# Kernel optimization log

Hardware: AMD Instinct MI355X
Metric: run time of the kernel (lower is better)

The kernel has to match this reference:

```python
"""Bidirectional hybrid encoder trunk: DEPTH post-norm (DeepNorm) layers.

Each layer:
  x <- LN1(alpha*x + 0.5*SwiGLU_1(x))            macaron half-step FFN
  x <- LN2(alpha*x + W_out[GLA | DilAttn | Conv](x @ W_in))
  x <- LN3(alpha*x + 0.5*SwiGLU_2(x))            macaron half-step FFN
The mixing width D_MIX = D_MODEL is split into three parallel head groups that
read the same normalised stream through ONE combined input projection W_in and
are concatenated into ONE output projection W_out:
  GLA   (768 ch): bidirectional gated linear attention, chunked, low-rank gates
  DIL   (768 ch): LongNet dilated sliding-window softmax attention with ALiBi
  CONV  (512 ch): Conformer conv module (GLU -> depthwise conv 31 -> LN -> swish)
Inputs: x (BATCH, SEQ, D_MODEL) float32 plus per-layer weights stacked on a
leading DEPTH axis. Output: (BATCH, SEQ, D_MODEL).
"""
import jax
import jax.numpy as jnp
from jax import lax
import numpy as np

D_MODEL = 2048
BATCH = 2
SEQ = 4096
DEPTH = 4

D_MIX = D_MODEL
GLA_HEADS = 4
GLA_DV = 3 * D_MIX // 8
GLA_DK = GLA_DV // 2
GLA_HD_K = GLA_DK // GLA_HEADS
GLA_HD_V = GLA_DV // GLA_HEADS
GLA_RANK = 16
GLA_TAU = 16.0
GLA_CHUNK = 64
DIL_HEADS = 6
DIL_HD = 128
DIL_DIM = DIL_HEADS * DIL_HD
DIL_BRANCHES = ((128, 1), (512, 4), (2048, 16))
DIL_QBLOCK = 128
CONV_C = D_MIX - GLA_DV - DIL_DIM
CONV_K = 31
D_FF = 5504
IN_SIZES = (GLA_DK, GLA_DK, GLA_DV, GLA_RANK, GLA_RANK, GLA_DV,
            DIL_DIM, DIL_DIM, DIL_DIM, 2 * CONV_C)
N_IN = sum(IN_SIZES)
DEEPNORM_ALPHA = (2.0 * DEPTH) ** 0.25
DEEPNORM_BETA = (8.0 * DEPTH) ** -0.25
LN_EPS = 1e-5


def layer_norm(x, g, b):
    xf = x.astype(jnp.float32)
    mu = jnp.mean(xf, axis=-1, keepdims=True)
    var = jnp.mean(jnp.square(xf - mu), axis=-1, keepdims=True)
    return ((xf - mu) * lax.rsqrt(var + LN_EPS) * g + b).astype(x.dtype)


def swiglu(h, w_gate, w_up, w_down):
    return (jax.nn.silu(h @ w_gate) * (h @ w_up)) @ w_down


def gla_scan(q, k, v, log_a):
    '''One direction of chunked GLA.
    q, k, log_a: (B,T,H,K); v: (B,T,H,V).  S_t = diag(a_t) S_{t-1} + k_t^T v_t,
    o_t = q_t S_t.  Returns (B,T,H,V) float32.'''
    B, T, H, K = q.shape
    V = v.shape[-1]
    C = GLA_CHUNK
    N = T // C
    qc = q.astype(jnp.float32).reshape(B, N, C, H, K)
    kc = k.astype(jnp.float32).reshape(B, N, C, H, K)
    vc = v.astype(jnp.float32).reshape(B, N, C, H, V)
    b = jnp.cumsum(log_a.reshape(B, N, C, H, K), axis=2)
    b_end = b[:, :, -1]
    q_dec = qc * jnp.exp(b)
    k_inv = kc * jnp.exp(-b)
    k_end = kc * jnp.exp(b_end[:, :, None] - b)
    causal = jnp.tril(jnp.ones((C, C), dtype=bool))
    att = jnp.einsum('bnchk,bnshk->bnhcs', q_dec, k_inv)
    att = jnp.where(causal, att, 0.0)
    o_intra = jnp.einsum('bnhcs,bnshv->bnchv', att, vc)
    u = jnp.einsum('bnshk,bnshv->bnhkv', k_end, vc)

    def step(S, xs):
        dec, un = xs
        return dec[..., None] * S + un, S

    S0 = jnp.zeros((B, H, K, V), jnp.float32)
    _, S_prev = lax.scan(step, S0, (jnp.exp(b_end).transpose(1, 0, 2, 3),
                                    u.transpose(1, 0, 2, 3, 4)))
    S_prev = S_prev.transpose(1, 0, 2, 3, 4)
    o_inter = jnp.einsum('bnchk,bnhkv->bnchv', q_dec, S_prev)
    return (o_intra + o_inter).reshape(B, T, H, V)


def dilated_attention(q, k, v):
    '''LongNet mixture of dilated centred windows with ALiBi, keys gathered by stride.
    q, k, v: (B,T,H,E). Each branch (w, d) attends to offsets d*j, |d*j| <= w/2.
    Branch outputs are merged weighted by their softmax denominators.'''
    B, T, H, E = q.shape
    offs = np.stack([d * np.arange(-((w // 2) // d), (w // 2) // d + 1)
                     for (w, d) in DIL_BRANCHES])
    slopes = 2.0 ** (-8.0 * np.arange(1, H + 1) / H)
    alibi = jnp.asarray(-slopes[:, None, None] * np.abs(offs)[None], jnp.float32)
    offs_j = jnp.asarray(offs, jnp.int32)
    scale = E ** -0.5

    def block(i):
        t0 = i * DIL_QBLOCK
        qb = lax.dynamic_slice_in_dim(q, t0, DIL_QBLOCK, axis=1)
        pos = t0 + jnp.arange(DIL_QBLOCK)[:, None, None] + offs_j[None]
        valid = (pos >= 0) & (pos < T)
        pc = jnp.clip(pos, 0, T - 1)
        kg = jnp.take(k, pc, axis=1)
        vg = jnp.take(v, pc, axis=1)
        s = jnp.einsum('bqhe,bqnjhe->bhqnj', qb, kg,
                       preferred_element_type=jnp.float32) * scale + alibi[:, None]
        s = jnp.where(valid[None, None], s, -1e30)
        m = jnp.max(s, axis=-1, keepdims=True)
        p = jnp.exp(s - m)
        z = jnp.sum(p, axis=-1, keepdims=True)
        o = jnp.einsum('bhqnj,bqnjhe->bqnhe', p / z, vg.astype(jnp.float32))
        lse = (m + jnp.log(z))[..., 0]
        wts = jax.nn.softmax(lse, axis=-1)
        return jnp.einsum('bhqn,bqnhe->bqhe', wts, o)

    out = lax.map(block, jnp.arange(T // DIL_QBLOCK))
    return out.transpose(1, 0, 2, 3, 4).reshape(B, T, H, E)


def hybrid_mixer(h, w_in, dec_w_f, dec_b_f, dec_w_b, dec_b_b, gla_norm_g,
                 conv_w, conv_b, conv_ln_g, conv_ln_b, w_out):
    B, T, _ = h.shape
    proj = h @ w_in
    idx = [int(c) for c in np.cumsum(IN_SIZES)[:-1]]
    gq, gk, gv, rf, rb, gg, dq, dk, dv, cv = jnp.split(proj, idx, axis=-1)

    q = gq.reshape(B, T, GLA_HEADS, GLA_HD_K) * (GLA_HD_K ** -0.5)
    k = gk.reshape(B, T, GLA_HEADS, GLA_HD_K)
    v = gv.reshape(B, T, GLA_HEADS, GLA_HD_V)
    la_f = (jax.nn.log_sigmoid((rf @ dec_w_f + dec_b_f).astype(jnp.float32)) / GLA_TAU
            ).reshape(B, T, GLA_HEADS, GLA_HD_K)
    la_b = (jax.nn.log_sigmoid((rb @ dec_w_b + dec_b_b).astype(jnp.float32)) / GLA_TAU
            ).reshape(B, T, GLA_HEADS, GLA_HD_K)
    o_f = gla_scan(q, k, v, la_f)
    o_b = jnp.flip(gla_scan(jnp.flip(q, 1), jnp.flip(k, 1), jnp.flip(v, 1),
                            jnp.flip(la_b, 1)), 1)
    o = o_f + o_b
    o = o * lax.rsqrt(jnp.mean(jnp.square(o), axis=-1, keepdims=True) + LN_EPS)
    o = o.reshape(B, T, GLA_DV) * gla_norm_g
    gla_out = (o * jax.nn.silu(gg.astype(jnp.float32))).astype(h.dtype)

    dil_out = dilated_attention(dq.reshape(B, T, DIL_HEADS, DIL_HD),
                                dk.reshape(B, T, DIL_HEADS, DIL_HD),
                                dv.reshape(B, T, DIL_HEADS, DIL_HD))
    dil_out = dil_out.reshape(B, T, DIL_DIM).astype(h.dtype)

    c_val, c_gate = jnp.split(cv, 2, axis=-1)
    u = c_val * jax.nn.sigmoid(c_gate)
    y = lax.conv_general_dilated(u, conv_w[:, None, :], window_strides=(1,),
                                 padding=[(CONV_K // 2, CONV_K // 2)],
                                 dimension_numbers=('NWC', 'WIO', 'NWC'),
                                 feature_group_count=CONV_C) + conv_b
    conv_out = jax.nn.silu(layer_norm(y, conv_ln_g, conv_ln_b))

    cat = jnp.concatenate([gla_out, dil_out, conv_out], axis=-1)
    return cat @ w_out


def setup_inputs(seed: int = 0) -> dict:
    key = jax.random.key(seed)
    ks = jax.random.split(key, 32)
    L, D, F = DEPTH, D_MODEL, D_FF

    def nrm(k, shape, scale):
        return jax.random.normal(k, shape, jnp.float32) * scale

    return {
        'x': nrm(ks[0], (BATCH, SEQ, D), 1.0),
        'ffn1_w_gate': nrm(ks[1], (L, D, F), D ** -0.5),
        'ffn1_w_up': nrm(ks[2], (L, D, F), D ** -0.5),
        'ffn1_w_down': nrm(ks[3], (L, F, D), DEEPNORM_BETA * F ** -0.5),
        'ln1_g': 1.0 + nrm(ks[4], (L, D), 0.02),
        'ln1_b': nrm(ks[5], (L, D), 0.02),
        'w_in': nrm(ks[6], (L, D, N_IN), D ** -0.5),
        'gla_decay_w_fwd': nrm(ks[7], (L, GLA_RANK, GLA_DK), GLA_RANK ** -0.5),
        'gla_decay_b_fwd': nrm(ks[8], (L, GLA_DK), 0.1),
        'gla_decay_w_bwd': nrm(ks[9], (L, GLA_RANK, GLA_DK), GLA_RANK ** -0.5),
        'gla_decay_b_bwd': nrm(ks[10], (L, GLA_DK), 0.1),
        'gla_norm_g': 1.0 + nrm(ks[11], (L, GLA_DV), 0.02),
        'conv_w': nrm(ks[12], (L, CONV_K, CONV_C), CONV_K ** -0.5),
        'conv_b': nrm(ks[13], (L, CONV_C), 0.02),
        'conv_ln_g': 1.0 + nrm(ks[14], (L, CONV_C), 0.02),
        'conv_ln_b': nrm(ks[15], (L, CONV_C), 0.02),
        'w_out': nrm(ks[16], (L, D_MIX, D), DEEPNORM_BETA * D_MIX ** -0.5),
        'ln2_g': 1.0 + nrm(ks[17], (L, D), 0.02),
        'ln2_b': nrm(ks[18], (L, D), 0.02),
        'ffn2_w_gate': nrm(ks[19], (L, D, F), D ** -0.5),
        'ffn2_w_up': nrm(ks[20], (L, D, F), D ** -0.5),
        'ffn2_w_down': nrm(ks[21], (L, F, D), DEEPNORM_BETA * F ** -0.5),
        'ln3_g': 1.0 + nrm(ks[22], (L, D), 0.02),
        'ln3_b': nrm(ks[23], (L, D), 0.02),
    }


def reference(x, ffn1_w_gate, ffn1_w_up, ffn1_w_down, ln1_g, ln1_b, w_in,
              gla_decay_w_fwd, gla_decay_b_fwd, gla_decay_w_bwd, gla_decay_b_bwd,
              gla_norm_g, conv_w, conv_b, conv_ln_g, conv_ln_b, w_out, ln2_g, ln2_b,
              ffn2_w_gate, ffn2_w_up, ffn2_w_down, ln3_g, ln3_b):
    for l in range(DEPTH):
        x = layer_norm(DEEPNORM_ALPHA * x
                       + 0.5 * swiglu(x, ffn1_w_gate[l], ffn1_w_up[l], ffn1_w_down[l]),
                       ln1_g[l], ln1_b[l])
        mix = hybrid_mixer(x, w_in[l], gla_decay_w_fwd[l], gla_decay_b_fwd[l],
                           gla_decay_w_bwd[l], gla_decay_b_bwd[l], gla_norm_g[l],
                           conv_w[l], conv_b[l], conv_ln_g[l], conv_ln_b[l], w_out[l])
        x = layer_norm(DEEPNORM_ALPHA * x + mix, ln2_g[l], ln2_b[l])
        x = layer_norm(DEEPNORM_ALPHA * x
                       + 0.5 * swiglu(x, ffn2_w_gate[l], ffn2_w_up[l], ffn2_w_down[l]),
                       ln3_g[l], ln3_b[l])
    return x
```

## Files before the change

kernel.hip:

```cpp
#include <hip/hip_runtime.h>
#include <cstdio>
#include <cstdint>
namespace pg8 {
#define PG8_LAS __attribute__((address_space(3)))
typedef unsigned short bf16_t;
typedef short bf16x8 __attribute__((ext_vector_type(8)));
typedef float f32x4 __attribute__((ext_vector_type(4)));
typedef unsigned u32x4 __attribute__((ext_vector_type(4)));
constexpr int BM = 256, BK = 64, HALF = 128, HTB = HALF * BK * 2  , STAGE_BYTES = 8 * HTB, NXCD = 8, WGM = 8;

__host__ __device__ __forceinline__ int lds_byte(int r, int c) { const int st = (r >> 4) * 2 + (c >> 5), rr = r & 15, cc = c & 31, ob = rr * 64 + cc * 2; return st * 1024 + (ob ^ (((ob >> 9) & 1) << 5)); }
__host__ __device__ __forceinline__ void stage_rc(int b, int& R, int& C) { const int st = b / 1024, sb = b % 1024, swz = sb ^ (((sb >> 9) & 1) << 5); R = (st >> 1) * 16 + swz / 64; C = (st & 1) * 32 + (swz % 64) / 2; }
__host__ __device__ __forceinline__ int perm32(int rho) { const int n = rho >> 4, i = rho & 15; return 8 * (i >> 2) + 4 * n + (i & 3); }

struct Unit { int pm, pn; };
struct Gemm { const bf16_t* A; const bf16_t* Bt; int M, N, K; };

struct StaticOrder {
    int nM, nN, nwg, G, c;
    __host__ __device__ void init(int M, int N, int G_, int c_) { nM = M / BM; nN = N / BM; nwg = nM * nN; G = G_; c = c_; }
    __host__ __device__ bool next(int i, Unit& u) const {
        const long L = (long)i * G + c; if (L >= nwg) return false;
        int wgid = (int)L; { const int q = nwg / NXCD, r = nwg % NXCD, xcd = wgid % NXCD, off = wgid / NXCD; wgid = (xcd < r ? xcd * (q + 1) : r * (q + 1) + (xcd - r) * q) + off; }
        const int nig = WGM * nN, gid = wgid / nig, fm = gid * WGM, gsz = (nM - fm) < WGM ? (nM - fm) : WGM;
// ... 265 lines not shown
    }
    nloc = mine > 0u ? mine : 1u; nx = cnt > 0u ? cnt : 1u;
}

__device__ __forceinline__ void xcd_barrier(const XcdBarrier& b) {
    asm volatile("s_waitcnt vmcnt(0)" ::: "memory");
    __syncthreads();
    if (threadIdx.x == 0) {
        unsigned* bar = b.bar;
        __builtin_amdgcn_s_waitcnt(0);
        unsigned nloc = b.st[0], nx = b.st[1];
        if (nloc == 0u) { xcd_barrier_complete(bar, b.x, nloc, nx); b.st[0] = nloc; b.st[1] = nx; }
        const unsigned old = xb_add(&bar[XB_XSUB(b.x)], 1u);
        const unsigned gen = old / nloc;
        if (old + 1u == (gen + 1u) * nloc) {
            __builtin_amdgcn_fence(__ATOMIC_RELEASE, "agent");
            asm volatile("s_waitcnt vmcnt(0)" ::: "memory");
            const unsigned og = xb_add(&bar[XB_TOP], 1u);
            const unsigned tg = og / nx;
            if (og + 1u == (tg + 1u) * nx) xb_add(&bar[XB_TOPGEN], 1u);
            else XB_SPIN(xb_ld(&bar[XB_TOPGEN]) == tg, bar);
            __builtin_amdgcn_fence(__ATOMIC_ACQUIRE, "agent");
            xb_add(&bar[XB_XGEN(b.x)], 1u);
            asm volatile("s_waitcnt vmcnt(0)" ::: "memory");
        } else {
            XB_SPIN(xb_ld(&bar[XB_XGEN(b.x)]) == gen, bar);
            __builtin_amdgcn_fence(__ATOMIC_ACQUIRE, "agent");
            asm volatile("s_waitcnt vmcnt(0)" ::: "memory");
        }
    }
    __syncthreads();
}
__device__ __forceinline__ void tr_item(const float* W, int N, bf16* WT, int K, int k0, int n0, int drow0, LAS float* scr, int lane) {
#pragma unroll 8
    for (int i = 0; i < 32; ++i) { const int kk = 2 * i + (lane >> 5); scr[kk * 33 + (lane & 31)] = W[(size_t)(k0 + kk) * N + n0 + (lane & 31)]; }
    LDS_WAIT(); asm volatile("" ::: "memory");
    const int c = lane & 7;
#pragma unroll
    for (int j = 0; j < 4; ++j) { const int n = (lane >> 3) + 8 * j; const LAS float* s = scr + (8 * c) * 33 + n;
        v4u o; o.x = pk2(s[0 * 33], s[1 * 33]); o.y = pk2(s[2 * 33], s[3 * 33]); o.z = pk2(s[4 * 33], s[5 * 33]); o.w = pk2(s[6 * 33], s[7 * 33]);
        *(GAS v4u*)(WT + (size_t)(drow0 + n) * K + k0 + 8 * c) = o; }
    LDS_WAIT(); asm volatile("" ::: "memory");
}
struct LayerW { const float *g1, *u1, *d1, *win, *wout, *g2, *u2, *d2; };
__device__ __forceinline__ void convert_phase(const LayerW& w, unsigned char* wsw, LAS unsigned char* lds, int bid, int G, int wave, int lane, int tid) {
    LAS float* scr = (LAS float*)(lds + wave * 16384);
    const int gw = bid * NWAVES + wave, NGW = G * NWAVES;
    constexpr int I_GU = (D / 64) * (FF / 32), I_DN = (FF / 64) * (D / 32), I_IN = (D / 64) * (NIN / 32), I_OUT = (D / 64) * (D / 32);
    constexpr int NITEMS = 6 * I_GU + I_IN + I_OUT; static_assert(I_GU == I_DN, "items");
    bf16* WGU1 = (bf16*)(wsw + WO_GU1); bf16* WD1 = (bf16*)(wsw + WO_D1); bf16* WIN = (bf16*)(wsw + WO_IN); bf16* WOUT = (bf16*)(wsw + WO_OUT); bf16* WGU2 = (bf16*)(wsw + WO_GU2); bf16* WD2 = (bf16*)(wsw + WO_D2);
    for (int it = gw; it < NITEMS; it += NGW) {
        int r = it;
        if (r < 4 * I_GU) {
            const int which = r / I_GU; r -= which * I_GU; const int nblk = FF / 32, kb = r / nblk, nb = r % nblk, n0 = 32 * nb;
            const float* W = which == 0 ? w.g1 : which == 1 ? w.u1 : which == 2 ? w.g2 : w.u2;
            tr_item(W, FF, which < 2 ? WGU1 : WGU2, D, 64 * kb, n0, 256 * (n0 / 128) + 128 * (which & 1) + (n0 % 128), scr, lane); continue; }
        r -= 4 * I_GU;
        if (r < 2 * I_DN) { const int which = r / I_DN; r -= which * I_DN; const int nblk = D / 32, kb = r / nblk, nb = r % nblk;
            tr_item(which ? w.d2 : w.d1, D, which ? WD2 : WD1, FF, 64 * kb, 32 * nb, 32 * nb, scr, lane); continue; }
        r -= 2 * I_DN;
        if (r < I_IN) { const int nblk = NIN / 32, kb = r / nblk, nb = r % nblk, n0 = 32 * nb;
            const int drow = n0 < 1536 ? n0 : (n0 == 1536 ? PC_RF : n0 - 32);
            tr_item(w.win, NIN, WIN, D, 64 * kb, n0, drow, scr, lane); continue; }
        r -= I_IN;
        { const int nblk = D / 32, kb = r / nblk, nb = r % nblk; tr_item(w.wout, D, WOUT, D, 64 * kb, 32 * nb, 32 * nb, scr, lane); }
    }
    { GAS v4u* p = (GAS v4u*)(WIN + (size_t)NIN * D); const int n16 = (NINP - NIN) * D / 8; const v4u z = {0u, 0u, 0u, 0u};
      for (int i = bid * NTHR + tid; i < n16; i += G * NTHR) p[i] = z; }
// ... 43 lines not shown
    for (int jj = 0; jj <= 128; ++jj) {
        const int kr = qi + jj, i = i0 - 64 + kr;
        const LAS bf16* kp = Ks + kr * DIL_PITCH + e * 16; const v4u a = *(const LAS v4u*)kp, c = *(const LAS v4u*)(kp + 8);
        float dot = q[0] * bflo(a.x) + q[1] * bfhi(a.x) + q[2] * bflo(a.y) + q[3] * bfhi(a.y) + q[4] * bflo(a.z) + q[5] * bfhi(a.z) + q[6] * bflo(a.w) + q[7] * bfhi(a.w)
                  + q[8] * bflo(c.x) + q[9] * bfhi(c.x) + q[10] * bflo(c.y) + q[11] * bfhi(c.y) + q[12] * bflo(c.z) + q[13] * bfhi(c.z) + q[14] * bflo(c.w) + q[15] * bfhi(c.w);
        dot += __shfl_xor(dot, 1); dot += __shfl_xor(dot, 2); dot += __shfl_xor(dot, 4);
        if (i >= 0 && i < L) {
            const int aj = jj < 64 ? 64 - jj : jj - 64;
            const float s = dot * scale - slope * (float)aj, mn = fmaxf(mx, s), corr = __expf(mx - mn), p = __expf(s - mn);
            const LAS bf16* vp = Vs + kr * DIL_PITCH + e * 16; const v4u va = *(const LAS v4u*)vp, vc = *(const LAS v4u*)(vp + 8);
            l = l * corr + p; mx = mn;
            acc[0] = acc[0] * corr + p * bflo(va.x); acc[1] = acc[1] * corr + p * bfhi(va.x); acc[2] = acc[2] * corr + p * bflo(va.y); acc[3] = acc[3] * corr + p * bfhi(va.y);
            acc[4] = acc[4] * corr + p * bflo(va.z); acc[5] = acc[5] * corr + p * bfhi(va.z); acc[6] = acc[6] * corr + p * bflo(va.w); acc[7] = acc[7] * corr + p * bfhi(va.w);
            acc[8] = acc[8] * corr + p * bflo(vc.x); acc[9] = acc[9] * corr + p * bfhi(vc.x); acc[10] = acc[10] * corr + p * bflo(vc.y); acc[11] = acc[11] * corr + p * bfhi(vc.y);
            acc[12] = acc[12] * corr + p * bflo(vc.z); acc[13] = acc[13] * corr + p * bfhi(vc.z); acc[14] = acc[14] * corr + p * bflo(vc.w); acc[15] = acc[15] * corr + p * bfhi(vc.w);
        }
    }
    const float inv = 1.f / l; const size_t tok = (size_t)b * T + tq;
    GAS f32x4* op = (GAS f32x4*)(OP + ((size_t)br * M + tok) * DD + h * DE + e * 16);
#pragma unroll
    for (int x = 0; x < 4; ++x) op[x] = (f32x4){acc[4 * x] * inv, acc[4 * x + 1] * inv, acc[4 * x + 2] * inv, acc[4 * x + 3] * inv};
    if (e == 0) LSE[((size_t)br * M + tok) * DH + h] = mx + __logf(l);
    __syncthreads();
}
__device__ __forceinline__ void dil_merge_item(int item, const float* OP, const float* LSE, bf16* CAT, int tid) {
    for (int e = tid; e < 32 * (DD / 4); e += NTHR) { const int tk = e / (DD / 4), c4 = e % (DD / 4), col = 4 * c4, h = col / DE; const size_t tok = (size_t)item * 32 + tk;
        const float l0 = LSE[((size_t)0 * M + tok) * DH + h], l1 = LSE[((size_t)1 * M + tok) * DH + h], l2 = LSE[((size_t)2 * M + tok) * DH + h];
        const float mm = fmaxf(l0, fmaxf(l1, l2)), w0 = __expf(l0 - mm), w1 = __expf(l1 - mm), w2 = __expf(l2 - mm), inv = 1.f / (w0 + w1 + w2);
        const f32x4 a = *(const GAS f32x4*)(OP + ((size_t)0 * M + tok) * DD + col), bq = *(const GAS f32x4*)(OP + ((size_t)1 * M + tok) * DD + col), c = *(const GAS f32x4*)(OP + ((size_t)2 * M + tok) * DD + col);
        const f32x4 o = (a * w0 + bq * w1 + c * w2) * inv; v2u w; w.x = pk2(o.x, o.y); w.y = pk2(o.z, o.w);
        *(GAS v2u*)(CAT + tok * D + GDV + col) = w; }
}
__device__ __forceinline__ void conv_item(int item, const bf16* PROJ, const float* cw, const float* cb, const float* lg, const float* lb, bf16* CAT, LAS unsigned char* lds, int tid, int wave, int lane) {
    const int b = item / (T / 32), t0 = (item % (T / 32)) * 32;
    LAS float* us = (LAS float*)lds;
    for (int c = tid; c < 62 * 64; c += NTHR) { const int rr = c >> 6, ch = c & 63, t = t0 - 15 + rr; float u[8];
        if (t >= 0 && t < T) { const bf16* rp = PROJ + ((size_t)b * T + t) * NINP + ch * 8; const v4u a = *(const GAS v4u*)(rp + PC_CVAL), g = *(const GAS v4u*)(rp + PC_CGATE);
            const float av[8] = {bflo(a.x), bfhi(a.x), bflo(a.y), bfhi(a.y), bflo(a.z), bfhi(a.z), bflo(a.w), bfhi(a.w)}, gv[8] = {bflo(g.x), bfhi(g.x), bflo(g.y), bfhi(g.y), bflo(g.z), bfhi(g.z), bflo(g.w), bfhi(g.w)};
#pragma unroll
            for (int x = 0; x < 8; ++x) u[x] = av[x] / (1.f + __expf(-gv[x]));
        } else {
#pragma unroll
            for (int x = 0; x < 8; ++x) u[x] = 0.f; }
        *(LAS f32x4*)(us + rr * CC + ch * 8) = (f32x4){u[0], u[1], u[2], u[3]}; *(LAS f32x4*)(us + rr * CC + ch * 8 + 4) = (f32x4){u[4], u[5], u[6], u[7]}; }
    __syncthreads();
    float y[32];
    { const int c = tid; const float bias = cb[c];
#pragma unroll
      for (int tk = 0; tk < 32; ++tk) y[tk] = bias;
      for (int j = 0; j < CK; ++j) { const float wj = cw[j * CC + c];
#pragma unroll
          for (int tk = 0; tk < 32; ++tk) y[tk] += us[(tk + j) * CC + c] * wj; } }
    __syncthreads();
#pragma unroll
    for (int tk = 0; tk < 32; ++tk) us[tk * CC + tid] = y[tk];
    __syncthreads();
    for (int q = 0; q < 4; ++q) { const int tk = wave * 4 + q; const LAS float* yr = us + tk * CC + lane * 8; float v[8]; float s = 0.f;
#pragma unroll
        for (int x = 0; x < 8; ++x) { v[x] = yr[x]; s += v[x]; }
        const float mean = wave_sum(s) * (1.f / CC); float s2 = 0.f;
#pragma unroll
        for (int x = 0; x < 8; ++x) { v[x] -= mean; s2 += v[x] * v[x]; }
        const float rstd = 1.f / sqrtf(wave_sum(s2) * (1.f / CC) + LN_EPS); float o[8];
#pragma unroll
        for (int x = 0; x < 8; ++x) { const float z = v[x] * rstd * lg[lane * 8 + x] + lb[lane * 8 + x]; o[x] = z / (1.f + __expf(-z)); }
        v4u w; w.x = pk2(o[0], o[1]); w.y = pk2(o[2], o[3]); w.z = pk2(o[4], o[5]); w.w = pk2(o[6], o[7]);
// ... 69 lines not shown
        if (tid < 384) {
            for (int s = 0; s < 64; ++s) { const float x = vv[s * 192 + v]; const LAS f32x4* ap = (const LAS f32x4*)(attT + s * 64 + 32 * cg);
#pragma unroll
                for (int i = 0; i < 8; ++i) { const f32x4 a = ap[i]; acc[4 * i] += a.x * x; acc[4 * i + 1] += a.y * x; acc[4 * i + 2] += a.z * x; acc[4 * i + 3] += a.w * x; } }
            const float* Sp = U + (cid + dir) * (GK * GV) + v;
            for (int k = 0; k < 96; ++k) { const float x = Sp[k * GV]; const LAS f32x4* qp = (const LAS f32x4*)(qdT + k * 64 + 32 * cg);
#pragma unroll
                for (int i = 0; i < 8; ++i) { const f32x4 a = qp[i]; acc[4 * i] += a.x * x; acc[4 * i + 1] += a.y * x; acc[4 * i + 2] += a.z * x; acc[4 * i + 3] += a.w * x; } }
        }
        __syncthreads();
    }
    if (tid < 384) {
#pragma unroll
        for (int i = 0; i < 32; ++i) obuf[(32 * cg + i) * 192 + v] = acc[i]; }
    __syncthreads();
    for (int cc = 0; cc < 8; ++cc) { const int c = wave * 8 + cc; float x[3], ss = 0.f;
#pragma unroll
        for (int j = 0; j < 3; ++j) { x[j] = obuf[c * 192 + lane + 64 * j]; ss += x[j] * x[j]; }
        const float r = 1.f / sqrtf(wave_sum(ss) * (1.f / GV) + LN_EPS);
#pragma unroll
        for (int j = 0; j < 3; ++j) { const int vc = lane + 64 * j; const float g = bf2f(PROJ[(tok0 + c) * NINP + PC_GG + h * GV + vc]);
            const float o = x[j] * r * gn[h * GV + vc] * (g / (1.f + __expf(-g))); CAT[(tok0 + c) * D + h * GV + vc] = (bf16)f2bf(o); } }
    __syncthreads();
}
typedef short bf16x8 __attribute__((ext_vector_type(8)));
#define MFMA16(a, b, c) __builtin_amdgcn_mfma_f32_16x16x32_bf16((a), (b), (c), 0, 0, 0)
__device__ __forceinline__ unsigned cvtpk(float lo, float hi) { return pk2(lo, hi); }
__device__ __forceinline__ bf16x8 frag_from(v2u lo, v2u hi) { v4u t = {lo.x, lo.y, hi.x, hi.y}; return __builtin_bit_cast(bf16x8, t); }

constexpr int DK_PITCH = 136, DV_PITCH = 264;
constexpr int DIL_VT_OFF = 256 * DK_PITCH * 2;
static_assert(DIL_VT_OFF + 128 * DV_PITCH * 2 <= 140000, "dil LDS");
__device__ __forceinline__ void dil_item2(int item, const bf16* PROJ, bf16* OPB, float* LSE, LAS unsigned char* lds, int tid) {
    const int tt = item & 31; int r3 = item >> 5; const int br = r3 % 3; r3 /= 3; const int h = r3 % DH, b = r3 / DH;
    const int d = br == 0 ? 1 : (br == 1 ? 4 : 16), tpr = 32 / d, res = tt / tpr, i0 = (tt % tpr) * 128, L = T / d;
    LAS bf16* Ks = (LAS bf16*)lds; LAS bf16* VTs = (LAS bf16*)(lds + DIL_VT_OFF);
    const bf16* base = PROJ + (size_t)b * T * NINP;
    const int lane = tid & 63, w = tid >> 6, ql = lane & 15, g = lane >> 4;
    const int tq = res + d * (i0 + 16 * w + ql);
    bf16x8 qf[4];
#pragma unroll
    for (int ks = 0; ks < 4; ++ks) qf[ks] = *(const GAS bf16x8*)(base + (size_t)tq * NINP + PC_DQ + h * DE + 32 * ks + 8 * g);
#pragma unroll 2
    for (int c = tid; c < 256 * 16; c += NTHR) { const int row = c >> 4, ch = c & 15, i = i0 - 64 + row;
        v4u kv = {0u, 0u, 0u, 0u}, vv = {0u, 0u, 0u, 0u};
        if (i >= 0 && i < L) { const bf16* rp = base + (size_t)(res + d * i) * NINP + h * DE + ch * 8; kv = *(const GAS v4u*)(rp + PC_DK); vv = *(const GAS v4u*)(rp + PC_DV); }
        *(LAS v4u*)(Ks + row * DK_PITCH + ch * 8) = kv;
        LAS bf16* vp = VTs + (ch * 8) * DV_PITCH + row;
        vp[0 * DV_PITCH] = (bf16)(vv.x & 0xffffu); vp[1 * DV_PITCH] = (bf16)(vv.x >> 16); vp[2 * DV_PITCH] = (bf16)(vv.y & 0xffffu); vp[3 * DV_PITCH] = (bf16)(vv.y >> 16);
        vp[4 * DV_PITCH] = (bf16)(vv.z & 0xffffu); vp[5 * DV_PITCH] = (bf16)(vv.z >> 16); vp[6 * DV_PITCH] = (bf16)(vv.w & 0xffffu); vp[7 * DV_PITCH] = (bf16)(vv.w >> 16); }
    __syncthreads();
    const float slope = exp2f(-8.0f * (float)(h + 1) / (float)DH) * (float)d, scale = 0.08838834764831845f;
    f32x4 st[9]; float mx = -1e30f;
#pragma unroll
    for (int kt = 0; kt < 9; ++kt) { f32x4 acc = {0.f, 0.f, 0.f, 0.f};
#pragma unroll
        for (int ks = 0; ks < 4; ++ks) { const bf16x8 a = *(const LAS bf16x8*)(Ks + (16 * w + 16 * kt + ql) * DK_PITCH + 32 * ks + 8 * g); acc = MFMA16(a, qf[ks], acc); }
#pragma unroll
        for (int e = 0; e < 4; ++e) { const int j = 16 * kt + 4 * g + e - 64 - ql, ik = i0 + 16 * w + ql + j; const int aj = j < 0 ? -j : j;
            const bool ok = (aj <= 64) && (ik >= 0) && (ik < L); const float s = ok ? acc[e] * scale - slope * (float)aj : -1e30f; acc[e] = s; mx = fmaxf(mx, s); }
        st[kt] = acc; }
    mx = fmaxf(mx, __shfl_xor(mx, 16)); mx = fmaxf(mx, __shfl_xor(mx, 32));
    float l = 0.f;
#pragma unroll
    for (int kt = 0; kt < 9; ++kt)
#pragma unroll
        for (int e = 0; e < 4; ++e) { const float p = __expf(st[kt][e] - mx); st[kt][e] = p; l += p; }
    l += __shfl_xor(l, 16); l += __shfl_xor(l, 32);
    bf16x8 pf[5];
#pragma unroll
    for (int t = 0; t < 4; ++t) { v4u u; u.x = cvtpk(st[2 * t][0], st[2 * t][1]); u.y = cvtpk(st[2 * t][2], st[2 * t][3]); u.z = cvtpk(st[2 * t + 1][0], st[2 * t + 1][1]); u.w = cvtpk(st[2 * t + 1][2], st[2 * t + 1][3]); pf[t] = __builtin_bit_cast(bf16x8, u); }
    { v4u u; u.x = cvtpk(st[8][0], st[8][1]); u.y = cvtpk(st[8][2], st[8][3]); u.z = 0u; u.w = 0u; pf[4] = __builtin_bit_cast(bf16x8, u); }
    const float inv = 1.f / l; const size_t tok = (size_t)b * T + tq;
    bf16* orow = OPB + ((size_t)br * M + tok) * DD + h * DE + 4 * g;
#pragma unroll
    for (int dt = 0; dt < 8; ++dt) { f32x4 o = {0.f, 0.f, 0.f, 0.f}; const LAS bf16* vrow = VTs + (16 * dt + ql) * DV_PITCH + 16 * w + 4 * g;
#pragma unroll
        for (int t = 0; t < 5; ++t) { const v2u lo = *(const LAS v2u*)(vrow + 32 * t), hi = *(const LAS v2u*)(vrow + 32 * t + (t < 4 ? 16 : 0)); o = MFMA16(frag_from(lo, hi), pf[t], o); }
        v2u wv; wv.x = cvtpk(o[0] * inv, o[1] * inv); wv.y = cvtpk(o[2] * inv, o[3] * inv); *(GAS v2u*)(orow + 16 * dt) = wv; }
    if (g == 0) LSE[((size_t)br * M + tok) * DH + h] = mx + __logf(l);
    __syncthreads();
}
__device__ __forceinline__ void dil_merge_item2(int item, const bf16* OPB, const float* LSE, bf16* CAT, int tid) {
    for (int e = tid; e < 32 * (DD / 4); e += NTHR) { const int tk = e / (DD / 4), c4 = e % (DD / 4), col = 4 * c4, h = col / DE; const size_t tok = (size_t)item * 32 + tk;
        const float l0 = LSE[((size_t)0 * M + tok) * DH + h], l1 = LSE[((size_t)1 * M + tok) * DH + h], l2 = LSE[((size_t)2 * M + tok) * DH + h];
        const float mm = fmaxf(l0, fmaxf(l1, l2)), w0 = __expf(l0 - mm), w1 = __expf(l1 - mm), w2 = __expf(l2 - mm), inv = 1.f / (w0 + w1 + w2);
        const v2u a = *(const GAS v2u*)(OPB + ((size_t)0 * M + tok) * DD + col), bq = *(const GAS v2u*)(OPB + ((size_t)1 * M + tok) * DD + col), c = *(const GAS v2u*)(OPB + ((size_t)2 * M + tok) * DD + col);
        const float o0 = (bflo(a.x) * w0 + bflo(bq.x) * w1 + bflo(c.x) * w2) * inv, o1 = (bfhi(a.x) * w0 + bfhi(bq.x) * w1 + bfhi(c.x) * w2) * inv;
        const float o2 = (bflo(a.y) * w0 + bflo(bq.y) * w1 + bflo(c.y) * w2) * inv, o3 = (bfhi(a.y) * w0 + bfhi(bq.y) * w1 + bfhi(c.y) * w2) * inv;
        v2u wv; wv.x = pk2(o0, o1); wv.y = pk2(o2, o3); *(GAS v2u*)(CAT + tok * D + GDV + col) = wv; }
}

constexpr int G_KT = 72, G_QP = 104;
__device__ __forceinline__ void vt_scatter(const bf16* PROJ, size_t tok0, int h, LAS bf16* VT, int tid) {
    for (int c = tid; c < 64 * 24; c += NTHR) { const int row = c / 24, ch = c % 24; const v4u a = *(const GAS v4u*)(PROJ + (tok0 + row) * NINP + PC_GV + h * GV + ch * 8); LAS bf16* vp = VT + (ch * 8) * G_KT + row;
        vp[0 * G_KT] = (bf16)(a.x & 0xffffu); vp[1 * G_KT] = (bf16)(a.x >> 16); vp[2 * G_KT] = (bf16)(a.y & 0xffffu); vp[3 * G_KT] = (bf16)(a.y >> 16);
        vp[4 * G_KT] = (bf16)(a.z & 0xffffu); vp[5 * G_KT] = (bf16)(a.z >> 16); vp[6 * G_KT] = (bf16)(a.w & 0xffffu); vp[7 * G_KT] = (bf16)(a.w >> 16); }
}
__device__ __forceinline__ void gla1_item2(int item, const bf16* PROJ, const float* wf, const float* bf_, const float* wb, const float* bb_, bf16* UT, float* LAF, float* LAB, float* DEC, LAS unsigned char* lds, int tid) {
    const int h = item & 3, n = (item >> 2) & 63, b = item >> 8; const size_t tok0 = (size_t)b * T + (size_t)n * GC;
    LAS float* cf = (LAS float*)lds; LAS float* cb = cf + 64 * 96; LAS float* rf = cb + 64 * 96; LAS float* rb = rf + 64 * 16;
    LAS bf16* KEF = (LAS bf16*)(lds + 57344); LAS bf16* KEB = KEF + 96 * G_KT; LAS bf16* VT = KEB + 96 * G_KT;
    for (int c = tid; c < 64 * 32; c += NTHR) { const int row = c >> 5, x = c & 31; const float v = bf2f(PROJ[(tok0 + row) * NINP + PC_RF + x]); if (x < 16) rf[row * 16 + x] = v; else rb[row * 16 + x - 16] = v; }
    vt_scatter(PROJ, tok0, h, VT, tid);
    __syncthreads();
    for (int idx = tid; idx < 64 * 96; idx += NTHR) { const int c = idx / 96, k = idx % 96, hk = h * GK + k; float zf = bf_[hk], zb = bb_[hk];
#pragma unroll
        for (int r = 0; r < 16; ++r) { zf += rf[c * 16 + r] * wf[r * GDK + hk]; zb += rb[c * 16 + r] * wb[r * GDK + hk]; }
        cf[idx] = (fminf(zf, 0.f) - __logf(1.f + __expf(-fabsf(zf)))) * (1.f / 16.f); cb[idx] = (fminf(zb, 0.f) - __logf(1.f + __expf(-fabsf(zb)))) * (1.f / 16.f); }
    __syncthreads();
    if (tid < 96) { float run = 0.f;
#pragma unroll 4
        for (int c = 0; c < 64; ++c) { run += cf[c * 96 + tid]; cf[c * 96 + tid] = run; } }
    else if (tid < 192) { const int k = tid - 96; float run = 0.f;
#pragma unroll 4
        for (int c = 63; c >= 0; --c) { run += cb[c * 96 + k]; cb[c * 96 + k] = run; } }
    __syncthreads();
    const size_t cid = ((size_t)(b * NCH + n) * GH + h) * 2;
    if (tid < 96) DEC[(cid + 0) * GK + tid] = __expf(cf[63 * 96 + tid]); else if (tid < 192) DEC[(cid + 1) * GK + tid - 96] = __expf(cb[tid - 96]);
    for (int idx = tid; idx < 64 * 96; idx += NTHR) { const int s = idx / 96, k = idx % 96; const float f = cf[idx], bk = cb[idx];
        LAF[(tok0 + s) * GDK + h * GK + k] = f; LAB[(tok0 + s) * GDK + h * GK + k] = bk;
        const float kv = bf2f(PROJ[(tok0 + s) * NINP + PC_GK + h * GK + k]);
        KEF[k * G_KT + s] = (bf16)f2bf(kv * __expf(cf[63 * 96 + k] - f)); KEB[k * G_KT + s] = (bf16)f2bf(kv * __expf(cb[k] - bk)); }
    __syncthreads();
    const int lane = tid & 63, w = tid >> 6, ql = lane & 15, g = lane >> 4;
#pragma unroll 1
    for (int ti = 0; ti < 9; ++ti) { const int idx = 9 * w + ti, kt = idx / 12, vt = idx % 12;
        const bf16x8 v0 = *(const LAS bf16x8*)(VT + (16 * vt + ql) * G_KT + 8 * g), v1 = *(const LAS bf16x8*)(VT + (16 * vt + ql) * G_KT + 32 + 8 * g);
#pragma unroll
        for (int dir = 0; dir < 2; ++dir) { const LAS bf16* KE = dir ? KEB : KEF; f32x4 acc = {0.f, 0.f, 0.f, 0.f};
            acc = MFMA16(*(const LAS bf16x8*)(KE + (16 * kt + ql) * G_KT + 8 * g), v0, acc); acc = MFMA16(*(const LAS bf16x8*)(KE + (16 * kt + ql) * G_KT + 32 + 8 * g), v1, acc);
            v2u wv; wv.x = cvtpk(acc[0], acc[1]); wv.y = cvtpk(acc[2], acc[3]);
            *(GAS v2u*)(UT + (cid + dir) * (GK * GV) + (size_t)(16 * vt + ql) * GK + 16 * kt + 4 * g) = wv; } }
    __syncthreads();
}
__device__ __forceinline__ void gla2_phase2(bf16* UT, const float* DEC, int bid, int G, int tid) {
    GAS unsigned* U32 = (GAS unsigned*)UT; constexpr int NP = GK * GV / 2;
    for (int pi = bid * NTHR + tid; pi < BATCH * GH * 2 * NP; pi += G * NTHR) {
        const int kv2 = pi % NP; int r = pi / NP; const int dir = r & 1; r >>= 1; const int h = r % GH, b = r / GH, k0 = (kv2 % (GK / 2)) * 2; float S0 = 0.f, S1 = 0.f;
#pragma unroll 1
        for (int st0 = 0; st0 < NCH; st0 += 8) { unsigned wv[8]; float d0[8], d1[8];
#pragma unroll
            for (int q = 0; q < 8; ++q) { const int n = dir ? NCH - 1 - (st0 + q) : st0 + q; const size_t cid = ((size_t)(b * NCH + n) * GH + h) * 2 + dir; wv[q] = U32[cid * NP + kv2]; d0[q] = DEC[cid * GK + k0]; d1[q] = DEC[cid * GK + k0 + 1]; }
#pragma unroll
            for (int q = 0; q < 8; ++q) { const int n = dir ? NCH - 1 - (st0 + q) : st0 + q; const size_t cid = ((size_t)(b * NCH + n) * GH + h) * 2 + dir; U32[cid * NP + kv2] = cvtpk(S0, S1); S0 = d0[q] * S0 + bflo(wv[q]); S1 = d1[q] * S1 + bfhi(wv[q]); } }
    }
}
__device__ __forceinline__ void gla3_item2(int item, const bf16* PROJ, const bf16* UT, const float* LAF, const float* LAB, const float* gn, bf16* CAT, LAS unsigned char* lds, int tid) {
    const int h = item & 3, n = (item >> 2) & 63, b = item >> 8; const size_t tok0 = (size_t)b * T + (size_t)n * GC;
    LAS bf16* QD = (LAS bf16*)lds; LAS bf16* KI = QD + 64 * G_QP; LAS bf16* VT = KI + 64 * G_QP; LAS bf16* ST = VT + 192 * G_KT; LAS float* SS = (LAS float*)(ST + 192 * G_QP);
    const int lane = tid & 63, w = tid >> 6, ql = lane & 15, g = lane >> 4, ct = w & 3, vh = w >> 2;
    vt_scatter(PROJ, tok0, h, VT, tid);
    f32x4 acc_o[6];
#pragma unroll
    for (int vt = 0; vt < 6; ++vt) acc_o[vt] = (f32x4){0.f, 0.f, 0.f, 0.f};
    const size_t cid = ((size_t)(b * NCH + n) * GH + h) * 2;
#pragma unroll 1
    for (int dir = 0; dir < 2; ++dir) {
        const float* LA = dir ? LAB : LAF;
        for (int idx = tid; idx < 64 * 96; idx += NTHR) { const int c = idx / 96, k = idx % 96; const float bc = LA[(tok0 + c) * GDK + h * GK + k];
            const float qv = bf2f(PROJ[(tok0 + c) * NINP + PC_GQ + h * GK + k]), kv = bf2f(PROJ[(tok0 + c) * NINP + PC_GK + h * GK + k]);
            QD[c * G_QP + k] = (bf16)f2bf(qv * 0.10206207261596577f * __expf(bc)); KI[c * G_QP + k] = (bf16)f2bf(kv * __expf(-bc)); }
        for (int c2 = tid; c2 < 192 * 12; c2 += NTHR) { const int row = c2 / 12, ch = c2 % 12; *(LAS v4u*)(ST + row * G_QP + ch * 8) = *(const GAS v4u*)(UT + (cid + dir) * (GK * GV) + (size_t)row * GK + ch * 8); }
        __syncthreads();
        bf16x8 qf[3];
#pragma unroll
        for (int ks = 0; ks < 3; ++ks) qf[ks] = *(const LAS bf16x8*)(QD + (16 * ct + ql) * G_QP + 32 * ks + 8 * g);
        f32x4 at[4];
#pragma unroll
        for (int s4 = 0; s4 < 4; ++s4) { f32x4 a = {0.f, 0.f, 0.f, 0.f};
#pragma unroll
            for (int ks = 0; ks < 3; ++ks) a = MFMA16(*(const LAS bf16x8*)(KI + (16 * s4 + ql) * G_QP + 32 * ks + 8 * g), qf[ks], a);
#pragma unroll
            for (int e = 0; e < 4; ++e) { const int s = 16 * s4 + 4 * g + e, c = 16 * ct + ql; const bool keep = dir ? (s >= c) : (s <= c); a[e] = keep ? a[e] : 0.f; }
            at[s4] = a; }
        bf16x8 pf[2];
#pragma unroll
        for (int t = 0; t < 2; ++t) { v4u u; u.x = cvtpk(at[2 * t][0], at[2 * t][1]); u.y = cvtpk(at[2 * t][2], at[2 * t][3]); u.z = cvtpk(at[2 * t + 1][0], at[2 * t + 1][1]); u.w = cvtpk(at[2 * t + 1][2], at[2 * t + 1][3]); pf[t] = __builtin_bit_cast(bf16x8, u); }
#pragma unroll
        for (int vt = 0; vt < 6; ++vt) { const int vrow = 96 * vh + 16 * vt + ql; f32x4 o = acc_o[vt];
#pragma unroll
// ... 54 lines not shown
#define LSE ((float*)(karg_ws() + WS_LSE))
#define wsw (karg_ws() + WS_W)
#define WGU1 ((bf16*)(wsw + WO_GU1))
#define WD1 ((bf16*)(wsw + WO_D1))
#define WIN ((bf16*)(wsw + WO_IN))
#define WOUT ((bf16*)(wsw + WO_OUT))
#define WGU2 ((bf16*)(wsw + WO_GU2))
#define WD2 ((bf16*)(wsw + WO_D2))
    for (int l = 0; l < DEPTH; ++l) {
        { IDS(); LayerW w; const size_t so = (size_t)l * D * FF;
          w.g1 = karg_in(1) + so; w.u1 = karg_in(2) + so; w.d1 = karg_in(3) + so; w.win = karg_in(6) + (size_t)l * D * NIN; w.wout = karg_in(16) + (size_t)l * D * D;
          w.g2 = karg_in(19) + so; w.u2 = karg_in(20) + so; w.d2 = karg_in(21) + so;
          convert_phase(w, wsw, lds, bid, G, wave, lane, tid);
          if (l == 0) cast_phase(karg_in(0), XB, bid, G, tid); }
        GRID_BAR();
        { IDS(); pg8::Gemm g{XB, WGU1, M, NGU, D}; pg8::StaticOrder S; S.init(M, NGU, G, bid); pg8::EpiSwiglu E{HB, FF};
          pg8::gemm_phase<pg8::EpiSwiglu, pg8::StaticOrder, true, true>(lds, g, S, E); }
        GRID_BAR();
        { IDS(); pg8::Gemm g{HB, WD1, M, D, FF}; pg8::StaticOrder S; S.init(M, D, G, bid); pg8::EpiResid E{l == 0 ? karg_in(0) : XF, Z, D, DN_ALPHA, 0.5f};
          pg8::gemm_phase<pg8::EpiResid, pg8::StaticOrder, true, true>(lds, g, S, E); }
        GRID_BAR();
        { IDS(); ln_phase(Z, karg_in(4) + (size_t)l * D, karg_in(5) + (size_t)l * D, XF, XB, bid, G, wave, lane); }
        GRID_BAR();
        { IDS(); pg8::Gemm g{XB, WIN, M, NINP, D}; pg8::StaticOrder S; S.init(M, NINP, G, bid); pg8::EpiBf16 E{PROJ, NINP};
          pg8::gemm_phase<pg8::EpiBf16, pg8::StaticOrder, true, true>(lds, g, S, E); }
        GRID_BAR();
        { IDS(); constexpr int N_DIL = BATCH * DH * 3 * 32, N_G1 = BATCH * NCH * GH, N_CV = BATCH * (T / 32);
          for (int it = bid; it < N_DIL + N_G1 + N_CV; it += G) {
              if (it < N_DIL) dil_item2(it, PROJ, OPB, LSE, lds, tid);
              else if (it < N_DIL + N_G1) gla1_item2(it - N_DIL, PROJ, karg_in(7) + (size_t)l * GR * GDK, karg_in(8) + (size_t)l * GDK, karg_in(9) + (size_t)l * GR * GDK, karg_in(10) + (size_t)l * GDK, UT, LAF, LAB, DEC, lds, tid);
              else conv_item(it - N_DIL - N_G1, PROJ, karg_in(12) + (size_t)l * CK * CC, karg_in(13) + (size_t)l * CC, karg_in(14) + (size_t)l * CC, karg_in(15) + (size_t)l * CC, CAT, lds, tid, wave, lane);
          } }
        GRID_BAR();
        { IDS(); gla2_phase2(UT, DEC, bid, G, tid); }
        GRID_BAR();
        { IDS(); constexpr int N_G3 = BATCH * NCH * GH, N_MG = M / 32;
          for (int it = bid; it < N_G3 + N_MG; it += G) {
              if (it < N_G3) gla3_item2(it, PROJ, UT, LAF, LAB, karg_in(11) + (size_t)l * GDV, CAT, lds, tid);
              else dil_merge_item2(it - N_G3, OPB, LSE, CAT, tid);
          } }
        GRID_BAR();
        { IDS(); pg8::Gemm g{CAT, WOUT, M, D, D}; pg8::StaticOrder S; S.init(M, D, G, bid); pg8::EpiResid E{XF, Z, D, DN_ALPHA, 1.0f};
          pg8::gemm_phase<pg8::EpiResid, pg8::StaticOrder, true, true>(lds, g, S, E); }
        GRID_BAR();
        { IDS(); ln_phase(Z, karg_in(17) + (size_t)l * D, karg_in(18) + (size_t)l * D, XF, XB, bid, G, wave, lane); }
        GRID_BAR();
        { IDS(); pg8::Gemm g{XB, WGU2, M, NGU, D}; pg8::StaticOrder S; S.init(M, NGU, G, bid); pg8::EpiSwiglu E{HB, FF};
          pg8::gemm_phase<pg8::EpiSwiglu, pg8::StaticOrder, true, true>(lds, g, S, E); }
        GRID_BAR();
        { IDS(); pg8::Gemm g{HB, WD2, M, D, FF}; pg8::StaticOrder S; S.init(M, D, G, bid); pg8::EpiResid E{XF, Z, D, DN_ALPHA, 0.5f};
          pg8::gemm_phase<pg8::EpiResid, pg8::StaticOrder, true, true>(lds, g, S, E); }
        GRID_BAR();
        { IDS(); ln_phase(Z, karg_in(22) + (size_t)l * D, karg_in(23) + (size_t)l * D, l == DEPTH - 1 ? karg_out() : XF, XB, bid, G, wave, lane); }
        GRID_BAR();
    }
}

extern "C" void kernel_launch(void* const* d_in, const int* in_sizes, int n_in, void* d_out, int out_size, void* d_ws, size_t ws_size, hipStream_t stream) {
    static int grid = 0;
    if (grid == 0) {
        if (n_in != 24 || in_sizes[0] != M * D || out_size != M * D || ws_size < WS_END) { fprintf(stderr, "kernel_launch: unexpected problem shape / workspace (n_in %d, ws %zu < %zu); nothing launched\n", n_in, ws_size, (size_t)WS_END); grid = -1; return; }
        int dev = 0, cus = 0, per_cu = 0;
        if (hipGetDevice(&dev) != hipSuccess || hipDeviceGetAttribute(&cus, hipDeviceAttributeMultiprocessorCount, dev) != hipSuccess) { grid = -1; return; }
        if (hipFuncSetAttribute((const void*)fwd_kernel, hipFuncAttributeMaxDynamicSharedMemorySize, LDS_BYTES) != hipSuccess) { fprintf(stderr, "kernel_launch: hipFuncSetAttribute failed\n"); grid = -1; return; }
        if (hipOccupancyMaxActiveBlocksPerMultiprocessor(&per_cu, (const void*)fwd_kernel, NTHR, LDS_BYTES) != hipSuccess || per_cu < 1) fprintf(stderr, "kernel_launch: occupancy query reports %d\n", per_cu);
        (void)hipGetLastError();
        grid = cus;
// ... 9 lines not shown
```

Measured before the change: 7.446 ms.

## Restructure GLA inter-chunk scan with LDS decays and batched loads

The GLA chunk-state scan is rewritten so that each workgroup handles one (batch, head, direction) slice. The slice's decay vectors are staged into LDS, and each thread processes four state elements, issuing all chunk loads up front before running the sequential scan. Weight transpose loads are also batched into registers using nontemporal loads, and several item functions gain opaque tid barriers so values stay in VGPRs or SGPRs. The aim is to cut global-memory latency stalls in the serial scan phase, at the cost of higher register pressure from holding a 64-entry load array.

```diff
diff --git a/kernel.hip b/kernel.hip
--- a/kernel.hip
+++ b/kernel.hip
@@ -321,8 +321,12 @@
     __syncthreads();
 }
 __device__ __forceinline__ void tr_item(const float* W, int N, bf16* WT, int K, int k0, int n0, int drow0, LAS float* scr, int lane) {
-#pragma unroll 8
-    for (int i = 0; i < 32; ++i) { const int kk = 2 * i + (lane >> 5); scr[kk * 33 + (lane & 31)] = W[(size_t)(k0 + kk) * N + n0 + (lane & 31)]; }
+    float tv[32];
+    { const GAS float* wp = (const GAS float*)W + (size_t)(k0 + (lane >> 5)) * N + n0 + (lane & 31);
+#pragma unroll
+      for (int i = 0; i < 32; ++i) tv[i] = __builtin_nontemporal_load(wp + (size_t)(2 * i) * N); }
+#pragma unroll
+    for (int i = 0; i < 32; ++i) scr[(2 * i + (lane >> 5)) * 33 + (lane & 31)] = tv[i];
     LDS_WAIT(); asm volatile("" ::: "memory");
     const int c = lane & 7;
 #pragma unroll
@@ -432,6 +436,7 @@
         *(GAS v2u*)(CAT + tok * D + GDV + col) = w; }
 }
 __device__ __forceinline__ void conv_item(int item, const bf16* PROJ, const float* cw, const float* cb, const float* lg, const float* lb, bf16* CAT, LAS unsigned char* lds, int tid, int wave, int lane) {
+    asm volatile("" : "+v"(tid)); lane = tid & 63; wave = __builtin_amdgcn_readfirstlane(tid >> 6);
     const int b = item / (T / 32), t0 = (item % (T / 32)) * 32;
     LAS float* us = (LAS float*)lds;
     for (int c = tid; c < 62 * 64; c += NTHR) { const int rr = c >> 6, ch = c & 63, t = t0 - 15 + rr; float u[8];
@@ -567,6 +572,7 @@
 constexpr int DIL_VT_OFF = 256 * DK_PITCH * 2;
 static_assert(DIL_VT_OFF + 128 * DV_PITCH * 2 <= 140000, "dil LDS");
 __device__ __forceinline__ void dil_item2(int item, const bf16* PROJ, bf16* OPB, float* LSE, LAS unsigned char* lds, int tid) {
+    asm volatile("" : "+v"(tid));
     const int tt = item & 31; int r3 = item >> 5; const int br = r3 % 3; r3 /= 3; const int h = r3 % DH, b = r3 / DH;
     const int d = br == 0 ? 1 : (br == 1 ? 4 : 16), tpr = 32 / d, res = tt / tpr, i0 = (tt % tpr) * 128, L = T / d;
     LAS bf16* Ks = (LAS bf16*)lds; LAS bf16* VTs = (LAS bf16*)(lds + DIL_VT_OFF);
@@ -617,6 +623,7 @@
     __syncthreads();
 }
 __device__ __forceinline__ void dil_merge_item2(int item, const bf16* OPB, const float* LSE, bf16* CAT, int tid) {
+    asm volatile("" : "+v"(tid));
     for (int e = tid; e < 32 * (DD / 4); e += NTHR) { const int tk = e / (DD / 4), c4 = e % (DD / 4), col = 4 * c4, h = col / DE; const size_t tok = (size_t)item * 32 + tk;
         const float l0 = LSE[((size_t)0 * M + tok) * DH + h], l1 = LSE[((size_t)1 * M + tok) * DH + h], l2 = LSE[((size_t)2 * M + tok) * DH + h];
         const float mm = fmaxf(l0, fmaxf(l1, l2)), w0 = __expf(l0 - mm), w1 = __expf(l1 - mm), w2 = __expf(l2 - mm), inv = 1.f / (w0 + w1 + w2);
@@ -633,6 +640,7 @@
         vp[4 * G_KT] = (bf16)(a.z & 0xffffu); vp[5 * G_KT] = (bf16)(a.z >> 16); vp[6 * G_KT] = (bf16)(a.w & 0xffffu); vp[7 * G_KT] = (bf16)(a.w >> 16); }
 }
 __device__ __forceinline__ void gla1_item2(int item, const bf16* PROJ, const float* wf, const float* bf_, const float* wb, const float* bb_, bf16* UT, float* LAF, float* LAB, float* DEC, LAS unsigned char* lds, int tid) {
+    asm volatile("" : "+v"(tid));
     const int h = item & 3, n = (item >> 2) & 63, b = item >> 8; const size_t tok0 = (size_t)b * T + (size_t)n * GC;
     LAS float* cf = (LAS float*)lds; LAS float* cb = cf + 64 * 96; LAS float* rf = cb + 64 * 96; LAS float* rb = rf + 64 * 16;
     LAS bf16* KEF = (LAS bf16*)(lds + 57344); LAS bf16* KEB = KEF + 96 * G_KT; LAS bf16* VT = KEB + 96 * G_KT;
@@ -669,19 +677,29 @@
             *(GAS v2u*)(UT + (cid + dir) * (GK * GV) + (size_t)(16 * vt + ql) * GK + 16 * kt + 4 * g) = wv; } }
     __syncthreads();
 }
-__device__ __forceinline__ void gla2_phase2(bf16* UT, const float* DEC, int bid, int G, int tid) {
-    GAS unsigned* U32 = (GAS unsigned*)UT; constexpr int NP = GK * GV / 2;
-    for (int pi = bid * NTHR + tid; pi < BATCH * GH * 2 * NP; pi += G * NTHR) {
-        const int kv2 = pi % NP; int r = pi / NP; const int dir = r & 1; r >>= 1; const int h = r % GH, b = r / GH, k0 = (kv2 % (GK / 2)) * 2; float S0 = 0.f, S1 = 0.f;
-#pragma unroll 1
-        for (int st0 = 0; st0 < NCH; st0 += 8) { unsigned wv[8]; float d0[8], d1[8];
-#pragma unroll
-            for (int q = 0; q < 8; ++q) { const int n = dir ? NCH - 1 - (st0 + q) : st0 + q; const size_t cid = ((size_t)(b * NCH + n) * GH + h) * 2 + dir; wv[q] = U32[cid * NP + kv2]; d0[q] = DEC[cid * GK + k0]; d1[q] = DEC[cid * GK + k0 + 1]; }
-#pragma unroll
-            for (int q = 0; q < 8; ++q) { const int n = dir ? NCH - 1 - (st0 + q) : st0 + q; const size_t cid = ((size_t)(b * NCH + n) * GH + h) * 2 + dir; U32[cid * NP + kv2] = cvtpk(S0, S1); S0 = d0[q] * S0 + bflo(wv[q]); S1 = d1[q] * S1 + bfhi(wv[q]); } }
+__device__ __forceinline__ void gla2_phase2(bf16* UT, const float* DEC, LAS unsigned char* lds, int bid, int G, int tid) {
+    constexpr int NQ = GK * GV / 4, WPS = NQ / NTHR;
+    static_assert(NQ % NTHR == 0, "scan units");
+    LAS float* dl = (LAS float*)lds;
+    for (int u = bid; u < BATCH * GH * 2 * WPS; u += G) {
+        const int sl = u / WPS, q = (u % WPS) * NTHR + tid, dir = sl & 1, h = (sl >> 1) % GH, b = (sl >> 1) / GH, k0 = (q % (GK / 4)) * 4;
+        for (int i = tid; i < NCH * GK; i += NTHR) { const int st = i / GK, k = i % GK, n = dir ? NCH - 1 - st : st; dl[i] = DEC[(((size_t)(b * NCH + n) * GH + h) * 2 + dir) * GK + k]; }
+        constexpr long CSTR = (long)GH * 2 * NQ; const long step = dir ? -CSTR : CSTR;
+        GAS v2u* p0 = (GAS v2u*)UT + ((((size_t)(b * NCH + (dir ? NCH - 1 : 0)) * GH + h) * 2 + dir) * NQ + (size_t)q);
+        v2u wv[NCH]; GAS v2u* p = p0;
+#pragma unroll
+        for (int st = 0; st < NCH; ++st) { wv[st] = *p; p += step; asm volatile("" : "+v"(p)); }
+        __syncthreads();
+        float S0 = 0.f, S1 = 0.f, S2 = 0.f, S3 = 0.f; p = p0;
+#pragma unroll
+        for (int st = 0; st < NCH; ++st) { const f32x4 dc = *(const LAS f32x4*)(dl + st * GK + k0);
+            v2u o; o.x = pk2(S0, S1); o.y = pk2(S2, S3); *p = o; p += step; asm volatile("" : "+v"(p));
+            S0 = dc.x * S0 + bflo(wv[st].x); S1 = dc.y * S1 + bfhi(wv[st].x); S2 = dc.z * S2 + bflo(wv[st].y); S3 = dc.w * S3 + bfhi(wv[st].y); }
+        __syncthreads();
     }
 }
 __device__ __forceinline__ void gla3_item2(int item, const bf16* PROJ, const bf16* UT, const float* LAF, const float* LAB, const float* gn, bf16* CAT, LAS unsigned char* lds, int tid) {
+    asm volatile("" : "+v"(tid));
     const int h = item & 3, n = (item >> 2) & 63, b = item >> 8; const size_t tok0 = (size_t)b * T + (size_t)n * GC;
     LAS bf16* QD = (LAS bf16*)lds; LAS bf16* KI = QD + 64 * G_QP; LAS bf16* VT = KI + 64 * G_QP; LAS bf16* ST = VT + 192 * G_KT; LAS float* SS = (LAS float*)(ST + 192 * G_QP);
     const int lane = tid & 63, w = tid >> 6, ql = lane & 15, g = lane >> 4, ct = w & 3, vh = w >> 2;
@@ -802,7 +820,7 @@
               else conv_item(it - N_DIL - N_G1, PROJ, karg_in(12) + (size_t)l * CK * CC, karg_in(13) + (size_t)l * CC, karg_in(14) + (size_t)l * CC, karg_in(15) + (size_t)l * CC, CAT, lds, tid, wave, lane);
           } }
         GRID_BAR();
-        { IDS(); gla2_phase2(UT, DEC, bid, G, tid); }
+        { IDS(); gla2_phase2(UT, DEC, lds, bid, G, tid); }
         GRID_BAR();
         { IDS(); constexpr int N_G3 = BATCH * NCH * GH, N_MG = M / 32;
           for (int it = bid; it < N_G3 + N_MG; it += G) {
```

After: 6.735 ms. 1.11x faster.
